# Kernel optimization log

Measured on AMD Instinct MI355X. Metric: run time of the kernel, lower is better.

The kernel has to match this reference:

```python
import jax, jax.numpy as jnp
from jax import lax

D_MODEL = 1024
BATCH = 8
SEQ = 4096
DEPTH = 1
DEC_BATCH = 8
DEC_SEQ = 32

CHUNK = 64
EPS = 1e-6
GLA_HEADS = 4
GLA_DK = 128
GLA_DV = 256
GLA_RANK = 16
GLA_TAU = 16.0
SWA_HEADS = 16
SWA_KV_HEADS = 2
SWA_HD = 64
SWA_GROUP = SWA_HEADS // SWA_KV_HEADS
WINDOW = 128
WIN_CHUNKS = WINDOW // CHUNK
D_FF = 2816

GLA_QK_W = GLA_HEADS * GLA_DK
GLA_V_W = GLA_HEADS * GLA_DV
SWA_Q_W = SWA_HEADS * SWA_HD
SWA_KV_W = SWA_KV_HEADS * SWA_HD
SPLITS = (GLA_QK_W, GLA_QK_W, GLA_V_W, GLA_V_W, GLA_RANK,
          SWA_Q_W, SWA_KV_W, SWA_KV_W, D_MODEL, D_MODEL)
IN_W = sum(SPLITS)


def rmsnorm(x, g):
    xf = x.astype(jnp.float32)
    y = xf * lax.rsqrt(jnp.mean(xf * xf, axis=-1, keepdims=True) + EPS)
    return (y * g.astype(jnp.float32)).astype(x.dtype)


def half_swiglu(x, norm_g, w_in, w_out):
    h = rmsnorm(x, norm_g)
    gate, up = jnp.split(h @ w_in, 2, axis=-1)
    return x + 0.5 * ((jax.nn.silu(gate) * up) @ w_out)


def in_projection(h, w_in):
    idx, off = [], 0
    for s in SPLITS[:-1]:
        off += s
        idx.append(off)
    return jnp.split(h @ w_in, idx, axis=-1)


def gla_features(q, k, v, glr, w_gate_up, b_gate):
    B, T, _ = q.shape
    def heads(a, d):
        return a.reshape(B, T, GLA_HEADS, d).transpose(0, 2, 1, 3)
    q = heads(q, GLA_DK) * (GLA_DK ** -0.5)
    k = heads(k, GLA_DK)
    v = heads(v, GLA_DV)
    logit = (glr @ w_gate_up + b_gate).astype(jnp.float32)
    log_alpha = heads(jax.nn.log_sigmoid(logit) / GLA_TAU, GLA_DK)
    return q, k, v, log_alpha


def gla_block(S, q, k, v, la):
    q, k, v = (a.astype(jnp.float32) for a in (q, k, v))
    L = q.shape[2]
    b = jnp.cumsum(la, axis=2)
    causal = jnp.arange(L)[:, None] >= jnp.arange(L)[None, :]
    diff = b[:, :, :, None, :] - b[:, :, None, :, :]
    decay = jnp.exp(jnp.where(causal[None, None, :, :, None], diff, -jnp.inf))
    A = jnp.einsum('bhtd,bhsd,bhtsd->bhts', q, k, decay)
    o = A @ v + jnp.einsum('bhtd,bhde->bhte', q * jnp.exp(b), S)
    bL = b[:, :, -1:, :]
    S_new = jnp.exp(bL[:, :, 0, :])[..., None] * S + \
        jnp.einsum('bhsd,bhse->bhde', k * jnp.exp(bL - b), v)
    return S_new, o


def gla_prompt(q, k, v, la):
    B, H, S, _ = q.shape
    nc = S // CHUNK
    def blocks(a):
        return a.reshape(B, H, nc, CHUNK, a.shape[-1]).transpose(2, 0, 1, 3, 4)
    S0 = jnp.zeros((B, H, GLA_DK, GLA_DV), jnp.float32)
    S_fin, o = lax.scan(lambda s, c: gla_block(s, *c), S0,
                        (blocks(q), blocks(k), blocks(v), blocks(la)))
    o = o.transpose(1, 2, 0, 3, 4).reshape(B, H, S, GLA_DV)
    return o, S_fin


def sink_softmax(s, sinks):
    sk = sinks.astype(jnp.float32).reshape(SWA_KV_HEADS, SWA_GROUP)[:, :, None, None]
    m = jnp.maximum(jnp.max(s, axis=-1, keepdims=True), sk)
    p = jnp.exp(s - m)
    return p / (jnp.sum(p, axis=-1, keepdims=True) + jnp.exp(sk - m))


def swa_prompt(q, k, v, sinks):
    B, S, _ = q.shape
    nc = S // CHUNK
    nk = (WIN_CHUNKS + 1) * CHUNK
    pad = WIN_CHUNKS * CHUNK
    q = q.reshape(B, nc, CHUNK, SWA_KV_HEADS, SWA_GROUP, SWA_HD)
    k = k.reshape(B, S, SWA_KV_HEADS, SWA_HD)
    v = v.reshape(B, S, SWA_KV_HEADS, SWA_HD)
    def band(a):
        ap = jnp.pad(a, ((0, 0), (pad, 0), (0, 0), (0, 0)))
        ap = ap.reshape(B, nc + WIN_CHUNKS, CHUNK, SWA_KV_HEADS, SWA_HD)
        return jnp.concatenate([ap[:, i:i + nc] for i in range(WIN_CHUNKS + 1)], axis=2)
    kb, vb = band(k), band(v)
    key_pos = (jnp.arange(nc) * CHUNK)[:, None] - pad + jnp.arange(nk)[None, :]
    valid = key_pos >= 0
    s = jnp.einsum('bcqkgd,bcjkd->bckgqj', q, kb).astype(jnp.float32) * (SWA_HD ** -0.5)
    s = jnp.where(valid[None, :, None, None, None, :], s, -jnp.inf)
    p = sink_softmax(s, sinks)
    o = jnp.einsum('bckgqj,bcjkd->bcqkgd', p.astype(vb.dtype), vb).reshape(B, S, SWA_Q_W)
    return o, k[:, -WINDOW:], v[:, -WINDOW:]


def swa_sample(q, k, v, sinks, cache_k, cache_v):
    B, T, _ = q.shape
    q = q.reshape(B, T, SWA_KV_HEADS, SWA_GROUP, SWA_HD)
    k_all = jnp.concatenate([cache_k.astype(k.dtype), k.reshape(B, T, SWA_KV_HEADS, SWA_HD)], axis=1)
    v_all = jnp.concatenate([cache_v.astype(v.dtype), v.reshape(B, T, SWA_KV_HEADS, SWA_HD)], axis=1)
    s = jnp.einsum('bqkgd,bjkd->bkgqj', q, k_all).astype(jnp.float32) * (SWA_HD ** -0.5)
    p = sink_softmax(s, sinks)
    o = jnp.einsum('bkgqj,bjkd->bqkgd', p.astype(v_all.dtype), v_all).reshape(B, T, SWA_Q_W)
    n = cache_k.shape[1]
    return o, k_all[:, -n:], v_all[:, -n:]


def token_mixing(x, norm_g, w_in, w_gate_up, b_gate, gla_norm_g, sinks,
                 w_br_gla, w_br_swa, w_out, state_gla=None, cache_k=None, cache_v=None):
    B, T, _ = x.shape
    h = rmsnorm(x, norm_g)
    gq, gk, gv, gr, glr, sq, sk, sv, gate_gla, gate_swa = in_projection(h, w_in)
    q, k, v, la = gla_features(gq, gk, gv, glr, w_gate_up, b_gate)
    if state_gla is None:
        o_gla, s_gla = gla_prompt(q, k, v, la)
    else:
        s_gla, o_gla = gla_block(state_gla.astype(jnp.float32), q, k, v, la)
    o_gla = rmsnorm(o_gla, gla_norm_g).astype(h.dtype)
    o_gla = o_gla.transpose(0, 2, 1, 3).reshape(B, T, GLA_V_W) * jax.nn.silu(gr)
    if cache_k is None:
        o_swa, k_keep, v_keep = swa_prompt(sq, sk, sv, sinks)
    else:
        o_swa, k_keep, v_keep = swa_sample(sq, sk, sv, sinks, cache_k, cache_v)
    merged = jax.nn.sigmoid(gate_gla) * (o_gla @ w_br_gla) + jax.nn.sigmoid(gate_swa) * (o_swa @ w_br_swa)
    return x + merged @ w_out, s_gla, k_keep, v_keep


def macaron_layer(x, ffn1, mix, ffn2, state_gla=None, cache_k=None, cache_v=None):
    x = half_swiglu(x, *ffn1)
    x, s_gla, k_keep, v_keep = token_mixing(x, *mix, state_gla=state_gla, cache_k=cache_k, cache_v=cache_v)
    x = half_swiglu(x, *ffn2)
    return x, s_gla, k_keep, v_keep


def setup_inputs(seed: int = 0) -> dict:
    key = jax.random.key(seed)
    ks = jax.random.split(key, 24)
    f32 = jnp.float32
    def nrm(k, shape, scale):
        return jax.random.normal(k, shape, f32) * scale
    L = DEPTH
    return {
        "x_prompt": nrm(ks[0], (BATCH, SEQ, D_MODEL), 1.0),
        "x_sample": nrm(ks[1], (DEC_BATCH, DEC_SEQ, D_MODEL), 1.0),
        "state_gla": nrm(ks[2], (L, DEC_BATCH, GLA_HEADS, GLA_DK, GLA_DV), 1.0),
        "cache_swa_k": nrm(ks[3], (L, DEC_BATCH, WINDOW, SWA_KV_HEADS, SWA_HD), 1.0),
        "cache_swa_v": nrm(ks[4], (L, DEC_BATCH, WINDOW, SWA_KV_HEADS, SWA_HD), 1.0),
        "norm_ffn1": 1.0 + nrm(ks[5], (L, D_MODEL), 0.02),
        "w_ffn1_in": nrm(ks[6], (L, D_MODEL, 2 * D_FF), D_MODEL ** -0.5),
        "w_ffn1_out": nrm(ks[7], (L, D_FF, D_MODEL), D_FF ** -0.5),
        "norm_mix": 1.0 + nrm(ks[8], (L, D_MODEL), 0.02),
        "w_in": nrm(ks[9], (L, D_MODEL, IN_W), D_MODEL ** -0.5),
        "w_gla_gate_up": nrm(ks[10], (L, GLA_RANK, GLA_QK_W), GLA_RANK ** -0.5),
        "b_gla_gate": nrm(ks[11], (L, GLA_QK_W), 0.1),
        "gla_norm": 1.0 + nrm(ks[12], (L, GLA_DV), 0.02),
        "swa_sinks": nrm(ks[13], (L, SWA_HEADS), 0.5),
        "w_branch_gla": nrm(ks[14], (L, GLA_V_W, D_MODEL), GLA_V_W ** -0.5),
        "w_branch_swa": nrm(ks[15], (L, SWA_Q_W, D_MODEL), SWA_Q_W ** -0.5),
        "w_out": nrm(ks[16], (L, D_MODEL, D_MODEL), D_MODEL ** -0.5),
        "norm_ffn2": 1.0 + nrm(ks[17], (L, D_MODEL), 0.02),
        "w_ffn2_in": nrm(ks[18], (L, D_MODEL, 2 * D_FF), D_MODEL ** -0.5),
        "w_ffn2_out": nrm(ks[19], (L, D_FF, D_MODEL), D_FF ** -0.5),
        "norm_final": 1.0 + nrm(ks[20], (D_MODEL,), 0.02),
    }


def reference(x_prompt, x_sample, state_gla, cache_swa_k, cache_swa_v,
              norm_ffn1, w_ffn1_in, w_ffn1_out, norm_mix, w_in, w_gla_gate_up, b_gla_gate,
              gla_norm, swa_sinks, w_branch_gla, w_branch_swa, w_out,
              norm_ffn2, w_ffn2_in, w_ffn2_out, norm_final):
    yp, ys = x_prompt, x_sample
    sg_p, sk_p, sv_p, sg_s, sk_s, sv_s = [], [], [], [], [], []
    for l in range(DEPTH):
        ffn1 = (norm_ffn1[l], w_ffn1_in[l], w_ffn1_out[l])
        mix = (norm_mix[l], w_in[l], w_gla_gate_up[l], b_gla_gate[l], gla_norm[l], swa_sinks[l],
               w_branch_gla[l], w_branch_swa[l], w_out[l])
        ffn2 = (norm_ffn2[l], w_ffn2_in[l], w_ffn2_out[l])
        yp, g_p, k_p, v_p = macaron_layer(yp, ffn1, mix, ffn2)
        ys, g_s, k_s, v_s = macaron_layer(ys, ffn1, mix, ffn2, state_gla[l], cache_swa_k[l], cache_swa_v[l])
        sg_p.append(g_p); sk_p.append(k_p); sv_p.append(v_p)
        sg_s.append(g_s); sk_s.append(k_s); sv_s.append(v_s)
    y_prompt = rmsnorm(yp, norm_final)
    y_sample = rmsnorm(ys, norm_final)
    return (y_prompt, y_sample,
            jnp.stack(sg_p), jnp.stack(sk_p), jnp.stack(sv_p),
            jnp.stack(sg_s), jnp.stack(sk_s), jnp.stack(sv_s))
```

## Files before the change

### kernel.hip

```cpp
#include <hip/hip_runtime.h>
#include <hip/hip_cooperative_groups.h>
#include <cstdio>
#include <cstdint>
namespace cg = cooperative_groups;


constexpr int D = 1024, NB = 8, SEQ = 4096, DEC_T = 32;
constexpr int MP = NB * SEQ, MS = NB * DEC_T, M = MP + MS;
constexpr int FF = 2816;
constexpr int GH = 4, GDK = 128, GDV = 256, GRANK = 16;
constexpr int SH = 16, SKV = 2, SHD = 64, WINDOW = 128;
constexpr float EPS = 1e-6f;
constexpr float LOG2E = 1.4426950408889634f;
constexpr int NA = 18 * 256;
constexpr int NBP = 8 * 256;
constexpr int S_GQ = 0, S_GK = 512, S_GV = 1024, S_GR = 2048, S_GLR = 3072, S_SQ = 3088, S_SK = 4112, S_SV = 4240, S_GG = 4368, S_GS = 5392, IN_W = 6416;

constexpr size_t O_Y = 0;
constexpr size_t O_SGP = (size_t)M * D;
constexpr size_t O_CKP = O_SGP + (size_t)NB * GH * GDK * GDV;
constexpr size_t O_CVP = O_CKP + (size_t)NB * WINDOW * SKV * SHD;
constexpr size_t O_SGS = O_CVP + (size_t)NB * WINDOW * SKV * SHD;
constexpr size_t O_CKS = O_SGS + (size_t)NB * GH * GDK * GDV;
constexpr size_t O_CVS = O_CKS + (size_t)NB * WINDOW * SKV * SHD;
constexpr size_t O_END = O_CVS + (size_t)NB * WINDOW * SKV * SHD;

constexpr size_t MiB = 1u << 20;
constexpr size_t R1 = (size_t)M * D * 2;
constexpr size_t WS_CTL = 0;
constexpr size_t WS_W1T = 1 * MiB;
constexpr size_t WS_W1OT = WS_W1T + (size_t)2 * FF * D * 2;
constexpr size_t WS_WAT = WS_W1OT + (size_t)D * FF * 2;
constexpr size_t WS_WBT = WS_WAT + (size_t)NA * D * 2;
constexpr size_t WS_WBRT = WS_WBT + (size_t)NBP * D * 2;
constexpr size_t WS_WOUTT = WS_WBRT + (size_t)D * 2 * D * 2;
constexpr size_t WS_W2T = WS_WOUTT + (size_t)D * D * 2;
constexpr size_t WS_W2OT = WS_W2T + (size_t)2 * FF * D * 2;
constexpr size_t WS_SSQ0 = WS_W2OT + (size_t)D * FF * 2;
constexpr size_t SSQ_BYTES = (size_t)M * 16 * 4;
constexpr size_t WS_SSQA = WS_SSQ0 + SSQ_BYTES;
constexpr size_t WS_SSQB = WS_SSQA + SSQ_BYTES;
constexpr int NUNIT_G = NB * 64 * GH + NB * GH;
constexpr size_t SSQS_BYTES = (size_t)MS * 64 * 4;
constexpr size_t WS_SSQ0S = WS_SSQB + SSQ_BYTES, WS_SSQAS = WS_SSQ0S + SSQS_BYTES, WS_SSQBS = WS_SSQAS + SSQS_BYTES;
constexpr size_t WS_GDEC = WS_SSQBS + SSQS_BYTES;
constexpr size_t WS_XB = (WS_GDEC + (size_t)NUNIT_G * 128 * 4 + 4095) & ~(size_t)4095;
constexpr size_t WS_T0 = WS_XB + R1;
constexpr size_t WS_T1 = WS_T0 + R1;
constexpr size_t WS_T2 = WS_T1 + R1;
constexpr size_t WS_T7 = WS_T2 + R1;
constexpr size_t WS_T8 = WS_T7 + R1;
constexpr size_t WS_SKV = WS_T8 + R1;
constexpr size_t WS_ABUF = WS_SKV + (size_t)M * 256 * 2;
constexpr size_t WS_GLR = WS_ABUF + (size_t)M * 256 * 2;
constexpr size_t WS_XSLOT = (WS_GLR + (size_t)M * 16 * 4 + 4095) & ~(size_t)4095;
constexpr size_t WS_END = WS_XSLOT + (size_t)(MP / 256) * 256 * 4 * 4;
constexpr int CW_PAN = 13312, CW_PAN_STRIDE = 16, CW_G3 = 8192;
constexpr size_t WS_ACT = WS_T0;
static_assert((size_t)M * FF * 2 <= 5 * R1, "act overlay");
static_assert(WS_END <= 512 * MiB, "workspace map must fit 512 MiB");

constexpr int RING_BYTES = 131072;
constexpr int PHASE_LDS = 155648;
constexpr int MISC_OFF = PHASE_LDS + 320;
constexpr int LDS_BYTES = 159744;
constexpr int NWAVES = 8;

#define GAS __attribute__((address_space(1)))
#define LAS __attribute__((address_space(3)))
typedef unsigned short bf16;
typedef unsigned v4u __attribute__((ext_vector_type(4)));
typedef unsigned v2u __attribute__((ext_vector_type(2)));
typedef float f32x4 __attribute__((ext_vector_type(4)));
typedef float f32x16 __attribute__((ext_vector_type(16)));
typedef short bf16x8 __attribute__((ext_vector_type(8)));
typedef float f32x2_t __attribute__((ext_vector_type(2)));
typedef __bf16 bf16x2_t __attribute__((ext_vector_type(2)));
#define LDS_WAIT() asm volatile("s_waitcnt lgkmcnt(0)" ::: "memory")
#define VM_WAIT() asm volatile("s_waitcnt vmcnt(0)" ::: "memory")
#define LDS_BAR() do { asm volatile("s_waitcnt lgkmcnt(0)" ::: "memory"); __builtin_amdgcn_s_barrier(); asm volatile("" ::: "memory"); } while (0)
__device__ __forceinline__ unsigned pk2(float lo, float hi) { f32x2_t v = {lo, hi}; bf16x2_t b = __builtin_convertvector(v, bf16x2_t); return __builtin_bit_cast(unsigned, b); }
__device__ __forceinline__ unsigned short f2bf(float f) { return (unsigned short)(pk2(f, 0.f) & 0xffffu); }
__device__ __forceinline__ float bf2f(unsigned short b) { return __uint_as_float((unsigned)b << 16); }
__device__ __forceinline__ float bflo(unsigned w) { return __uint_as_float(w << 16); }
__device__ __forceinline__ float bfhi(unsigned w) { return __uint_as_float(w & 0xffff0000u); }
__device__ __forceinline__ float fast_exp2(float x) { return __builtin_amdgcn_exp2f(x); }
__device__ __forceinline__ float fast_exp(float x) { return __builtin_amdgcn_exp2f(x * LOG2E); }
__device__ __forceinline__ float fast_rcp(float x) { return __builtin_amdgcn_rcpf(x); }
__device__ __forceinline__ float sigmoidf_(float x) { return fast_rcp(1.0f + fast_exp(-x)); }
__device__ __forceinline__ float siluf_(float x) { return x * sigmoidf_(x); }
// ... 44 lines not shown
    }
};

typedef f32x4 Acc[2][2][4][2];

struct EpiSwiglu {
    static constexpr bool PERM = true, FUSED = false;
    bf16_t* O; const float* ssqp;
    __device__ __forceinline__ bool keep(const Unit&) const { return false; }
    __device__ __forceinline__ void operator()(Acc& acc, const Unit& u, int wr, int wc, int fr, int fq) const {
        const int row0 = u.pm * BM + wr * 64 + fr, col0 = u.pn * HALF + wc * 32 + 8 * fq;
        float rsa[2][4]; rows_rstd(rsa, ssqp, row0, fq);
#pragma unroll
        for (int ai = 0; ai < 2; ++ai)
#pragma unroll
            for (int m = 0; m < 4; ++m) {
                const int row = row0 + ai * HALF + m * 16; const float rs = rsa[ai][m];
                float o[8];
#pragma unroll
                for (int n = 0; n < 2; ++n)
#pragma unroll
                    for (int j = 0; j < 4; ++j) { const float g = acc[ai][0][m][n][j] * rs, up = acc[ai][1][m][n][j] * rs; o[n * 4 + j] = siluf_(g) * up; }
                u32x4 w; w.x = pk2(o[0], o[1]); w.y = pk2(o[2], o[3]); w.z = pk2(o[4], o[5]); w.w = pk2(o[6], o[7]);
                *(u32x4*)(O + (size_t)row * FF + col0) = w;
            }
    }
};
template <bool RES_BF16> struct EpiResid {
    static constexpr bool PERM = true, FUSED = false;
    const float* res_f32; bf16_t* XBo; float* ssqp; float alpha;
    __device__ __forceinline__ bool keep(const Unit&) const { return false; }
    __device__ __forceinline__ void operator()(Acc& acc, const Unit& u, int wr, int wc, int fr, int fq) const {
        const int col0 = u.pn * BM + wc * 32 + 8 * fq;
#pragma unroll
        for (int ai = 0; ai < 2; ++ai)
#pragma unroll
            for (int m = 0; m < 4; ++m) {
                const int row = u.pm * BM + ai * HALF + wr * 64 + m * 16 + fr;
                float ss = 0.f;
#pragma unroll
                for (int bj = 0; bj < 2; ++bj) {
                    const size_t off = (size_t)row * D + col0 + bj * HALF;
                    f32x4 r0, r1;
                    if (RES_BF16) { const u32x4 rb = *(const u32x4*)(XBo + off); r0 = (f32x4){bflo(rb.x), bfhi(rb.x), bflo(rb.y), bfhi(rb.y)}; r1 = (f32x4){bflo(rb.z), bfhi(rb.z), bflo(rb.w), bfhi(rb.w)}; }
                    else { r0 = *(const f32x4*)(res_f32 + off); r1 = *(const f32x4*)(res_f32 + off + 4); }
                    const f32x4 v0 = r0 + acc[ai][bj][m][0] * alpha, v1 = r1 + acc[ai][bj][m][1] * alpha;
                    u32x4 w; w.x = pk2(v0[0], v0[1]); w.y = pk2(v0[2], v0[3]); w.z = pk2(v1[0], v1[1]); w.w = pk2(v1[2], v1[3]); *(u32x4*)(XBo + off) = w;
                    ss += (v0[0] * v0[0] + v0[1] * v0[1]) + (v0[2] * v0[2] + v0[3] * v0[3]) + (v1[0] * v1[0] + v1[1] * v1[1]) + (v1[2] * v1[2] + v1[3] * v1[3]);
                }
                ss += __shfl_xor(ss, 16); ss += __shfl_xor(ss, 32);
                if (ssqp && fq == 0) ssqp[(size_t)row * 16 + u.pn * 4 + wc] = ss;
                if (m & 1) asm volatile("" ::: "memory");
            }
    }
};
struct EpiProjA {
    static constexpr bool PERM = true, FUSED = false;
    bf16_t *QK, *V, *SQ, *GR, *SKVb; float* GLR; float* out; const float* ssqp;
    __device__ __forceinline__ bool keep(const Unit&) const { return false; }
    __device__ __forceinline__ void operator()(Acc& acc, const Unit& u, int wr, int wc, int fr, int fq) const {
        const int pn = u.pn;
        bf16_t* dst; int ld = D, cbase; float scale = 1.f; int mode = 0;
        if (pn < 4) { dst = QK; cbase = pn * BM; if (pn < 2) scale = 0.08838834764831845f; }
        else if (pn < 8) { dst = V; cbase = (pn - 4) * BM; }
        else if (pn < 12) { dst = SQ; cbase = (pn - 8) * BM; scale = 0.125f * LOG2E; }
        else if (pn < 16) { dst = GR; cbase = (pn - 12) * BM; mode = 1; }
        else if (pn == 16) { dst = SKVb; ld = 256; cbase = 0; mode = 2; }
        else { dst = SKVb; cbase = 0; mode = 3; }
        float rsa[2][4]; rows_rstd(rsa, ssqp, u.pm * BM + wr * 64 + fr, fq);
#pragma unroll
        for (int ai = 0; ai < 2; ++ai)
#pragma unroll
            for (int m = 0; m < 4; ++m) {
                const int row = u.pm * BM + ai * HALF + wr * 64 + m * 16 + fr; const float rs = rsa[ai][m] * scale;
#pragma unroll
                for (int bj = 0; bj < 2; ++bj) {
                    const int within = bj * HALF + wc * 32 + 8 * fq;
                    f32x4 v0 = acc[ai][bj][m][0] * rs, v1 = acc[ai][bj][m][1] * rs;
                    if (mode == 3) { if (within < GRANK) { *(f32x4*)(GLR + (size_t)row * 16 + within) = v0; *(f32x4*)(GLR + (size_t)row * 16 + within + 4) = v1; } continue; }
                    if (mode == 1) {
#pragma unroll
                        for (int j = 0; j < 4; ++j) { v0[j] = siluf_(v0[j]); v1[j] = siluf_(v1[j]); }
                    }
                    u32x4 w; w.x = pk2(v0[0], v0[1]); w.y = pk2(v0[2], v0[3]); w.z = pk2(v1[0], v1[1]); w.w = pk2(v1[2], v1[3]);
                    *(u32x4*)(dst + (size_t)row * ld + cbase + within) = w;
// ... 9 lines not shown
};
struct EpiProjB {
    static constexpr bool PERM = true, FUSED = false;
    bf16_t *R, *SS; const float* ssqp;
    __device__ __forceinline__ bool keep(const Unit&) const { return false; }
    __device__ __forceinline__ void operator()(Acc& acc, const Unit& u, int wr, int wc, int fr, int fq) const {
        const int row0 = u.pm * BM + wr * 64 + fr, col0 = u.pn * HALF + wc * 32 + 8 * fq;
        float rsa[2][4]; rows_rstd(rsa, ssqp, row0, fq);
#pragma unroll
        for (int ai = 0; ai < 2; ++ai)
#pragma unroll
            for (int m = 0; m < 4; ++m) {
                const int row = row0 + ai * HALF + m * 16; const float rs = rsa[ai][m];
                float r[8], ss[8];
#pragma unroll
                for (int n = 0; n < 2; ++n)
#pragma unroll
                    for (int j = 0; j < 4; ++j) { const float eg = fast_exp(-acc[ai][0][m][n][j] * rs), es = fast_exp(-acc[ai][1][m][n][j] * rs);
                        ss[n * 4 + j] = fast_rcp(1.0f + es); r[n * 4 + j] = (1.0f + es) * fast_rcp(1.0f + eg); }
                u32x4 w; w.x = pk2(r[0], r[1]); w.y = pk2(r[2], r[3]); w.z = pk2(r[4], r[5]); w.w = pk2(r[6], r[7]);
                *(u32x4*)(R + (size_t)row * D + col0) = w;
                w.x = pk2(ss[0], ss[1]); w.y = pk2(ss[2], ss[3]); w.z = pk2(ss[4], ss[5]); w.w = pk2(ss[6], ss[7]);
                *(u32x4*)(SS + (size_t)row * D + col0) = w;
            }
    }
};
struct EpiBranch {
    static constexpr bool PERM = true, FUSED = false;
    const bf16_t *R, *SS; bf16_t* O;
    __device__ __forceinline__ bool keep(const Unit& u) const { return u.sub == 0; }
    __device__ __forceinline__ void operator()(Acc& acc, const Unit& u, int wr, int wc, int fr, int fq) const {
        const int col0 = u.pn * BM + wc * 32 + 8 * fq;
        const bf16_t* G = u.sub == 0 ? R : SS;
#pragma unroll
        for (int ai = 0; ai < 2; ++ai)
#pragma unroll
            for (int m = 0; m < 4; ++m) {
                const int row = u.pm * BM + ai * HALF + wr * 64 + m * 16 + fr;
#pragma unroll
                for (int bj = 0; bj < 2; ++bj) {
                    const size_t off = (size_t)row * D + col0 + bj * HALF;
                    const u32x4 s = *(const u32x4*)(G + off);
                    const float gv[8] = {bflo(s.x), bfhi(s.x), bflo(s.y), bfhi(s.y), bflo(s.z), bfhi(s.z), bflo(s.w), bfhi(s.w)};
                    if (u.sub == 0) {
#pragma unroll
                        for (int j = 0; j < 4; ++j) { acc[ai][bj][m][0][j] *= gv[j]; acc[ai][bj][m][1][j] *= gv[4 + j]; }
                    } else {
                        float o[8];
#pragma unroll
                        for (int j = 0; j < 4; ++j) { o[j] = acc[ai][bj][m][0][j] * gv[j]; o[4 + j] = acc[ai][bj][m][1][j] * gv[4 + j]; }
                        u32x4 w; w.x = pk2(o[0], o[1]); w.y = pk2(o[2], o[3]); w.z = pk2(o[4], o[5]); w.w = pk2(o[6], o[7]);
                        *(u32x4*)(O + off) = w;
                    }
                }
            }
    }
};
constexpr int EX_OFF = 131072;
struct EpiFinal {
    static constexpr bool PERM = true, FUSED = true;
    const bf16_t* XBr; float* Y; const float* gfin; unsigned* xslot; unsigned* cnt; float alpha;
    __device__ __forceinline__ bool keep(const Unit&) const { return false; }
    __device__ __forceinline__ void fused(Acc& acc, const Unit& u, int wr, int wc, int fr, int fq, PG8_LAS unsigned char* lds, int wid, int lane) const {
        PG8_LAS float* P = (PG8_LAS float*)(lds + EX_OFF); PG8_LAS float* Sx = (PG8_LAS float*)(lds + EX_OFF + 4096);
        const int col0 = u.pn * BM + wc * 32 + 8 * fq;
#pragma unroll
        for (int ai = 0; ai < 2; ++ai)
#pragma unroll
            for (int m = 0; m < 4; ++m) {
                const int lr = ai * HALF + wr * 64 + m * 16 + fr; const size_t grow = (size_t)(u.pm * BM + lr) * D;
                float ss = 0.f;
#pragma unroll
                for (int bj = 0; bj < 2; ++bj) {
                    const u32x4 rb = *(const u32x4*)(XBr + grow + col0 + bj * HALF);
                    const f32x4 r0 = {bflo(rb.x), bfhi(rb.x), bflo(rb.y), bfhi(rb.y)}, r1 = {bflo(rb.z), bfhi(rb.z), bflo(rb.w), bfhi(rb.w)};
                    const f32x4 v0 = r0 + acc[ai][bj][m][0] * alpha, v1 = r1 + acc[ai][bj][m][1] * alpha;
                    acc[ai][bj][m][0] = v0; acc[ai][bj][m][1] = v1;
                    ss += (v0[0] * v0[0] + v0[1] * v0[1]) + (v0[2] * v0[2] + v0[3] * v0[3]) + (v1[0] * v1[0] + v1[1] * v1[1]) + (v1[2] * v1[2] + v1[3] * v1[3]);
                }
                ss += __shfl_xor(ss, 16); ss += __shfl_xor(ss, 32);
                if (fq == 0) P[lr * 4 + wc] = ss;
                if (m & 1) asm volatile("" ::: "memory");
            }
        asm volatile("s_waitcnt lgkmcnt(0)" ::: "memory"); __builtin_amdgcn_s_barrier(); asm volatile("" ::: "memory");
        const int row = wid * 32 + (lane & 31);
        if (lane < 32) {
            const float s4 = (P[row * 4 + 0] + P[row * 4 + 1]) + (P[row * 4 + 2] + P[row * 4 + 3]);
            __hip_atomic_store(xslot + ((size_t)(u.pm * BM + row) * 4 + u.pn), __float_as_uint(s4), __ATOMIC_RELAXED, __HIP_MEMORY_SCOPE_AGENT);
        }
        asm volatile("s_waitcnt vmcnt(0)" ::: "memory");
        if (lane == 0) __hip_atomic_fetch_add(cnt + CW_PAN_STRIDE * u.pm, 1u, __ATOMIC_RELAXED, __HIP_MEMORY_SCOPE_AGENT);
        if (wid == 0) {
            unsigned spins = 0;
            while ((unsigned)__builtin_amdgcn_readfirstlane((int)__hip_atomic_load(cnt + CW_PAN_STRIDE * u.pm, __ATOMIC_RELAXED, __HIP_MEMORY_SCOPE_AGENT)) < 32u) { __builtin_amdgcn_s_sleep(2); if (++spins > (1u << 24)) break; }
            __builtin_amdgcn_fence(__ATOMIC_ACQUIRE, "agent");
        }
        asm volatile("s_waitcnt vmcnt(0) lgkmcnt(0)" ::: "memory"); __builtin_amdgcn_s_barrier(); asm volatile("" ::: "memory");
        if (lane < 32) {
            const unsigned* sl = xslot + (size_t)(u.pm * BM + row) * 4; float t = 0.f;
#pragma unroll
            for (int q = 0; q < 4; ++q) t += __uint_as_float(__hip_atomic_load(sl + q, __ATOMIC_RELAXED, __HIP_MEMORY_SCOPE_AGENT));
            Sx[row] = __builtin_amdgcn_rsqf(t * (1.0f / D) + EPS);
        }
        asm volatile("s_waitcnt lgkmcnt(0)" ::: "memory"); __builtin_amdgcn_s_barrier(); asm volatile("" ::: "memory");
        f32x4 gv[2][2];
#pragma unroll
        for (int bj = 0; bj < 2; ++bj) { gv[bj][0] = *(const f32x4*)(gfin + col0 + bj * HALF); gv[bj][1] = *(const f32x4*)(gfin + col0 + bj * HALF + 4); }
#pragma unroll
        for (int ai = 0; ai < 2; ++ai)
#pragma unroll
            for (int m = 0; m < 4; ++m) {
                const int lr = ai * HALF + wr * 64 + m * 16 + fr; const size_t grow = (size_t)(u.pm * BM + lr) * D; const float rs = Sx[lr];
#pragma unroll
                for (int bj = 0; bj < 2; ++bj) {
                    *(f32x4*)(Y + grow + col0 + bj * HALF) = acc[ai][bj][m][0] * rs * gv[bj][0];
// ... 764 lines not shown
        float r[4], ss[4];
#pragma unroll
        for (int j = 0; j < 4; ++j) { const float eg = fast_exp(-c[0][j] * rs), es = fast_exp(-c[1][j] * rs); ss[j] = fast_rcp(1.0f + es); r[j] = (1.0f + es) * fast_rcp(1.0f + eg); }
        v2u w; w.x = pk2(r[0], r[1]); w.y = pk2(r[2], r[3]); *(v2u*)(R + (size_t)m * D + n0 + 4 * fq) = w;
        w.x = pk2(ss[0], ss[1]); w.y = pk2(ss[2], ss[3]); *(v2u*)(SS + (size_t)m * D + n0 + 4 * fq) = w;
    }
}
__device__ __forceinline__ void sg_branch(const Args& a, Frame& F) {
    const int gw = F.vcu * NWAVES + F.wave, NGW = F.G * NWAVES, fr = F.lane & 15, fq = F.lane >> 4;
    unsigned char* ws = a.ws;
    const bf16* Wt = (const bf16*)(ws + WS_WBRT);
    const bf16* GG = (const bf16*)(ws + WS_T0); const bf16* GS = (const bf16*)(ws + WS_T7); bf16* O = (bf16*)(ws + WS_T8);
    LAS f32x4* xch = (LAS f32x4*)F.lds;
    for (int it = gw; it < 2 * 16 * (D / 16); it += NGW) {
        const int id = it >> 1, kh = it & 1;
        const int mb = id & 15, nb = id >> 4, m = MP + mb * 16 + fr, n0 = 16 * nb + 4 * fq;
        const bf16* Asrc = (const bf16*)(ws + (kh ? WS_T2 : WS_T1));
        const bf16* bp[1] = {Wt + (size_t)(16 * nb + fr) * (2 * D) + kh * D + 8 * fq};
        f32x4 c[1] = {{0.f, 0.f, 0.f, 0.f}};
        sg_kloop<1>(c, Asrc + (size_t)m * D + 8 * fq, bp, D);
        __syncthreads();
        if (kh) xch[(F.wave >> 1) * 64 + F.lane] = c[0];
        __syncthreads();
        if (!kh) {
            const f32x4 cb = xch[(F.wave >> 1) * 64 + F.lane];
            const v2u g = *(const v2u*)(GG + (size_t)m * D + n0), sv = *(const v2u*)(GS + (size_t)m * D + n0);
            const float rr[4] = {bflo(g.x), bfhi(g.x), bflo(g.y), bfhi(g.y)}, ss[4] = {bflo(sv.x), bfhi(sv.x), bflo(sv.y), bfhi(sv.y)};
            v2u w; w.x = pk2((c[0][0] * rr[0] + cb[0]) * ss[0], (c[0][1] * rr[1] + cb[1]) * ss[1]); w.y = pk2((c[0][2] * rr[2] + cb[2]) * ss[2], (c[0][3] * rr[3] + cb[3]) * ss[3]);
            *(v2u*)(O + (size_t)m * D + n0) = w;
        }
    }
}

__device__ __forceinline__ void g3_rows4(bf16* OG, const bf16* GR, int lane, int m0, int mstride, int mend) {
    v4u ov[4][2], gv4[4][2];
#pragma unroll
    for (int r = 0; r < 4; ++r) { const int m = m0 + r * mstride; if (m < mend) {
        ov[r][0] = *(const v4u*)(OG + (size_t)m * D + 16 * lane); ov[r][1] = *(const v4u*)(OG + (size_t)m * D + 16 * lane + 8);
        gv4[r][0] = *(const v4u*)(GR + (size_t)m * D + 16 * lane); gv4[r][1] = *(const v4u*)(GR + (size_t)m * D + 16 * lane + 8); } }
#pragma unroll
    for (int r = 0; r < 4; ++r) { const int m = m0 + r * mstride; if (m < mend) {
        const v4u o0 = ov[r][0], o1 = ov[r][1], g0 = gv4[r][0], g1 = gv4[r][1];
        float ovf[16] = {bflo(o0.x), bfhi(o0.x), bflo(o0.y), bfhi(o0.y), bflo(o0.z), bfhi(o0.z), bflo(o0.w), bfhi(o0.w), bflo(o1.x), bfhi(o1.x), bflo(o1.y), bfhi(o1.y), bflo(o1.z), bfhi(o1.z), bflo(o1.w), bfhi(o1.w)};
        const float gvf[16] = {bflo(g0.x), bfhi(g0.x), bflo(g0.y), bfhi(g0.y), bflo(g0.z), bfhi(g0.z), bflo(g0.w), bfhi(g0.w), bflo(g1.x), bfhi(g1.x), bflo(g1.y), bfhi(g1.y), bflo(g1.z), bfhi(g1.z), bflo(g1.w), bfhi(g1.w)};
        float ss = 0.f;
#pragma unroll
        for (int j = 0; j < 16; ++j) ss += ovf[j] * ovf[j];
        ss += __shfl_xor(ss, 1); ss += __shfl_xor(ss, 2); ss += __shfl_xor(ss, 4); ss += __shfl_xor(ss, 8);
        const float rs = __builtin_amdgcn_rsqf(ss * (1.0f / GDV) + EPS);
#pragma unroll
        for (int j = 0; j < 16; ++j) ovf[j] = ovf[j] * rs * gvf[j];
        v4u w0, w1;
        w0.x = pk2(ovf[0], ovf[1]); w0.y = pk2(ovf[2], ovf[3]); w0.z = pk2(ovf[4], ovf[5]); w0.w = pk2(ovf[6], ovf[7]);
        w1.x = pk2(ovf[8], ovf[9]); w1.y = pk2(ovf[10], ovf[11]); w1.z = pk2(ovf[12], ovf[13]); w1.w = pk2(ovf[14], ovf[15]);
        *(v4u*)(OG + (size_t)m * D + 16 * lane) = w0; *(v4u*)(OG + (size_t)m * D + 16 * lane + 8) = w1; } }
}

template <int K> __device__ __forceinline__ void run_phase(const Args& args, LAS unsigned char* ldsp) {
    Frame F;
    { int t = threadIdx.x; asm volatile("" : "+v"(t)); F.tid = t; }
    F.lds = ldsp; F.lane = F.tid & 63; F.wave = __builtin_amdgcn_readfirstlane(F.tid >> 6);
    F.G = gridDim.x; { const int bx = blockIdx.x; F.vcu = (F.G % 8 == 0) ? (bx % 8) * (F.G / 8) + bx / 8 : bx; }
    F.out = args.out; F.ws = args.ws;
    unsigned char* ws = args.ws;
    const int gw = F.vcu * NWAVES + F.wave, NGW = F.G * NWAVES;
    bf16* XB = (bf16*)(ws + WS_XB); bf16* ACT = (bf16*)(ws + WS_ACT);
    float* X = args.out + O_Y;
    (void)gw; (void)NGW; (void)XB; (void)ACT; (void)X;
    if constexpr (K == 0) { p0_prologue(args, F); }
    if constexpr (K == 1) {
        pg8::Gemm g{XB, XB, (const bf16*)(ws + WS_W1T), D, D, D, 1}; pg8::StaticOrder S; S.init(MP / 256, 2 * FF / 256, 1, F.G, (int)blockIdx.x);
        pg8::EpiSwiglu E{ACT, (const float*)(ws + WS_SSQ0)};
        pg8::gemm_phase<pg8::EpiSwiglu, true>(F.lds, g, S, E);
        sg_swiglu(args, F, (const bf16*)(ws + WS_W1T), (const float*)(ws + WS_SSQ0S));
    }
    if constexpr (K == 2) {
        pg8::Gemm g{ACT, ACT, (const bf16*)(ws + WS_W1OT), FF, FF, FF, 1}; pg8::StaticOrder S; S.init(MP / 256, D / 256, 1, F.G, (int)blockIdx.x);
        pg8::EpiResid<true> E{nullptr, XB, (float*)(ws + WS_SSQA), 0.5f};
        pg8::gemm_phase<pg8::EpiResid<true>, true>(F.lds, g, S, E);
        sg_resid(args, F, ACT, FF, (const bf16*)(ws + WS_W1OT), FF, nullptr, 0.5f, (float*)(ws + WS_SSQAS));
    }
    if constexpr (K == 3) {
        pg8::Gemm g{XB, XB, (const bf16*)(ws + WS_WAT), D, D, D, 1}; pg8::StaticOrder S; S.init(MP / 256, NA / 256, 1, F.G, (int)blockIdx.x);
        pg8::EpiProjA E{(bf16*)(ws + WS_T0), (bf16*)(ws + WS_T1), (bf16*)(ws + WS_T2), (bf16*)(ws + WS_T8), (bf16*)(ws + WS_SKV), (float*)(ws + WS_GLR), args.out, (const float*)(ws + WS_SSQA)};
        pg8::gemm_phase<pg8::EpiProjA, true>(F.lds, g, S, E);
        sg_proj(args, F);
    }
    if constexpr (K == 4) {
#define G1_SEQ(u) ((u) < NB * 64 * GH ? (u) >> 8 : NB + (((u) - NB * 64 * GH) >> 2))
#define G1_CHK(u) ((u) < NB * 64 * GH ? ((u) >> 2) & 63 : 0)
// ... 28 lines not shown
    if constexpr (K == 12) {
        constexpr int NSWA_P = NB * 64 * SKV;
        unsigned* qhead = (unsigned*)(ws + WS_CTL) + 12288;
        volatile LAS unsigned* qslot = (volatile LAS unsigned*)(F.lds + MISC_OFF) + 16;
        unsigned t0 = 0, t1 = 0;
        if (F.tid == 0) { t0 = __hip_atomic_fetch_add(qhead, 1u, __ATOMIC_RELAXED, __HIP_MEMORY_SCOPE_AGENT); t1 = __hip_atomic_fetch_add(qhead, 1u, __ATOMIC_RELAXED, __HIP_MEMORY_SCOPE_AGENT); qslot[0] = t0; qslot[1] = t1; }
        __syncthreads();
        int u = (int)qslot[0], u1 = (int)qslot[1];
        SwaRegs RA, RB;
        if (u < NSWA_P) swa_p_load(RA, args, u, F.tid);
        while (u < NSWA_P) {
            unsigned tn = 0;
            if (F.tid == 0) tn = __hip_atomic_fetch_add(qhead, 1u, __ATOMIC_RELAXED, __HIP_MEMORY_SCOPE_AGENT);
            if (u1 < NSWA_P) swa_p_load(RB, args, u1, F.tid);
            swa_p_compute(RA, args, F, u);
            if (F.tid == 0) qslot[2] = tn;
            LDS_BAR();
            const int u2 = (int)qslot[2];
            if (u1 >= NSWA_P) break;
            if (F.tid == 0) tn = __hip_atomic_fetch_add(qhead, 1u, __ATOMIC_RELAXED, __HIP_MEMORY_SCOPE_AGENT);
            if (u2 < NSWA_P) swa_p_load(RA, args, u2, F.tid);
            swa_p_compute(RB, args, F, u1);
            if (F.tid == 0) qslot[3] = tn;
            LDS_BAR();
            u = u2; u1 = (int)qslot[3];
        }
        if (F.vcu & 1) {
            LDS_BAR();
            LAS float* scr = (LAS float*)(F.lds + F.wave * 16384);
            for (int l = (F.vcu >> 1) * NWAVES + F.wave; l < P0_NLATE; l += (F.G >> 1) * NWAVES) p0_weight_item(args, P0_NEARLY + l, scr, F.lane);
        }
    }
    if constexpr (K == 6) {
        for (int m0 = MP + gw; m0 < M; m0 += 4 * NGW) g3_rows4((bf16*)(ws + WS_T1), (const bf16*)(ws + WS_T8), F.lane, m0, NGW, M);
        __syncthreads();
        pg8::Gemm g{XB, XB, (const bf16*)(ws + WS_WBT), D, D, D, 1}; pg8::StaticOrder S; S.init(MP / 256, NBP / 256, 1, F.G, (int)blockIdx.x);
        pg8::EpiProjB E{(bf16*)(ws + WS_T0), (bf16*)(ws + WS_T7), (const float*)(ws + WS_SSQA)};
        pg8::gemm_phase<pg8::EpiProjB, true>(F.lds, g, S, E);
        sg_gates(args, F);
    }
    if constexpr (K == 7) {
        pg8::Gemm g{(const bf16*)(ws + WS_T1), (const bf16*)(ws + WS_T2), (const bf16*)(ws + WS_WBRT), D, 2 * D, D, 2}; pg8::StaticOrder S; S.init(MP / 256, D / 256, 2, F.G, (int)blockIdx.x);
        { pg8::Unit u0, u1; const bool has0 = S.next(0, u0), has1 = S.next(2, u1);
          if (has0) {
              for (int k = 0; k < 2; ++k) { const int base = u0.pm * 256 + u0.pn * 64 + F.wave * 8 + 4 * k; g3_rows4((bf16*)(ws + WS_T1), (const bf16*)(ws + WS_T8), F.lane, base, 1, base + 4); }
              if (has1) for (int k = 0; k < 2; ++k) { const int base = u1.pm * 256 + u1.pn * 64 + F.wave * 8 + 4 * k; g3_rows4((bf16*)(ws + WS_T1), (const bf16*)(ws + WS_T8), F.lane, base, 1, base + 4); }
              asm volatile("s_waitcnt vmcnt(0)" ::: "memory");
              __syncthreads();
              if (F.tid == 0) {
                  unsigned* cnt = (unsigned*)(ws + WS_CTL) + CW_G3 + CW_PAN_STRIDE * u0.pm;
                  __builtin_amdgcn_fence(__ATOMIC_RELEASE, "agent");
                  asm volatile("s_waitcnt vmcnt(0)" ::: "memory");
                  __hip_atomic_fetch_add(cnt, 1u, __ATOMIC_RELAXED, __HIP_MEMORY_SCOPE_AGENT);
                  unsigned spins = 0;
                  while (__hip_atomic_load(cnt, __ATOMIC_RELAXED, __HIP_MEMORY_SCOPE_AGENT) < 4u) { __builtin_amdgcn_s_sleep(2); if (++spins > (1u << 24)) break; }
                  __builtin_amdgcn_fence(__ATOMIC_ACQUIRE, "agent");
                  asm volatile("s_waitcnt vmcnt(0)" ::: "memory");
              }
              __syncthreads();
          } }
        pg8::EpiBranch E{(const bf16*)(ws + WS_T0), (const bf16*)(ws + WS_T7), (bf16*)(ws + WS_T8)};
        pg8::gemm_phase<pg8::EpiBranch, true>(F.lds, g, S, E);
        sg_branch(args, F);
    }
    if constexpr (K == 8) {
        pg8::Gemm g{(const bf16*)(ws + WS_T8), (const bf16*)(ws + WS_T8), (const bf16*)(ws + WS_WOUTT), D, D, D, 1}; pg8::StaticOrder S; S.init(MP / 256, D / 256, 1, F.G, (int)blockIdx.x);
        pg8::EpiResid<true> E{nullptr, XB, (float*)(ws + WS_SSQB), 1.0f};
        pg8::gemm_phase<pg8::EpiResid<true>, true>(F.lds, g, S, E);
        sg_resid(args, F, (const bf16*)(ws + WS_T8), D, (const bf16*)(ws + WS_WOUTT), D, nullptr, 1.0f, (float*)(ws + WS_SSQBS));
    }
    if constexpr (K == 9) {
        pg8::Gemm g{XB, XB, (const bf16*)(ws + WS_W2T), D, D, D, 1}; pg8::StaticOrder S; S.init(MP / 256, 2 * FF / 256, 1, F.G, (int)blockIdx.x);
        pg8::EpiSwiglu E{ACT, (const float*)(ws + WS_SSQB)};
        pg8::gemm_phase<pg8::EpiSwiglu, true>(F.lds, g, S, E);
        sg_swiglu(args, F, (const bf16*)(ws + WS_W2T), (const float*)(ws + WS_SSQBS));
    }
    if constexpr (K == 10) {
        pg8::Gemm g{ACT, ACT, (const bf16*)(ws + WS_W2OT), FF, FF, FF, 1}; pg8::StaticOrder S; S.init(MP / 256, D / 256, 1, F.G, (int)blockIdx.x);
        pg8::EpiFinal E{XB, X, args.in[20], (unsigned*)(ws + WS_XSLOT), (unsigned*)(ws + WS_CTL) + CW_PAN, 0.5f};
        pg8::gemm_phase<pg8::EpiFinal, true>(F.lds, g, S, E);
        sg_resid(args, F, ACT, FF, (const bf16*)(ws + WS_W2OT), FF, nullptr, 0.5f, nullptr);
    }
    if constexpr (K == 11) {
        const f32x4* gf = (const f32x4*)args.in[20];
        f32x4 g4[4];
#pragma unroll
        for (int q = 0; q < 4; ++q) g4[q] = gf[4 * F.lane + q];
        for (int m0 = MP + gw; m0 < M; m0 += 4 * NGW) {
            v4u xv[4][2];
#pragma unroll
            for (int r = 0; r < 4; ++r) { const int m = m0 + r * NGW; if (m < M) { xv[r][0] = *(const v4u*)(XB + (size_t)m * D + 16 * F.lane); xv[r][1] = *(const v4u*)(XB + (size_t)m * D + 16 * F.lane + 8); } }
#pragma unroll
            for (int r = 0; r < 4; ++r) { const int m = m0 + r * NGW; if (m < M) {
// ... 52 lines not shown
```

Baseline: 2.037 ms.

## Move GLA output norm into phase 6 and batch epilogue residual loads

The per-row GLA output RMSNorm×gate pass (g3) used to be split: decode rows ran in phase 6, while prompt rows ran inside phase 7, each covered by a per-panel atomic counter spin-wait before the branch GEMM. Now all rows, prompt and decode, are normalized in phase 6 before the existing phase boundary, so the spin-wait and the counter region are removed. The residual, branch and fused epilogues also issue all their residual or gate global loads up front into registers, with precomputed base offsets, instead of loading inside the loop. This raises register pressure in the epilogues and gives up the overlap of the norm pass with the start of the branch GEMM.

```diff
diff --git a/kernel.hip b/kernel.hip
--- a/kernel.hip
+++ b/kernel.hip
@@ -55,7 +55,7 @@
 constexpr size_t WS_GLR = WS_ABUF + (size_t)M * 256 * 2;
 constexpr size_t WS_XSLOT = (WS_GLR + (size_t)M * 16 * 4 + 4095) & ~(size_t)4095;
 constexpr size_t WS_END = WS_XSLOT + (size_t)(MP / 256) * 256 * 4 * 4;
-constexpr int CW_PAN = 13312, CW_PAN_STRIDE = 16, CW_G3 = 8192;
+constexpr int CW_PAN = 13312, CW_PAN_STRIDE = 16;
 constexpr size_t WS_ACT = WS_T0;
 static_assert((size_t)M * FF * 2 <= 5 * R1, "act overlay");
 static_assert(WS_END <= 512 * MiB, "workspace map must fit 512 MiB");
@@ -166,6 +166,16 @@
     __device__ __forceinline__ bool keep(const Unit&) const { return false; }
     __device__ __forceinline__ void operator()(Acc& acc, const Unit& u, int wr, int wc, int fr, int fq) const {
         const int col0 = u.pn * BM + wc * 32 + 8 * fq;
+        const char* rbase = (const char*)XBo + (size_t)u.pm * BM * D * 2; const unsigned loff = (unsigned)((wr * 64 + fr) * D + col0) * 2u;
+        u32x4 rb[2][4][2];
+        if (RES_BF16) {
+#pragma unroll
+            for (int ai = 0; ai < 2; ++ai)
+#pragma unroll
+                for (int m = 0; m < 4; ++m)
+#pragma unroll
+                    for (int bj = 0; bj < 2; ++bj) rb[ai][m][bj] = *(const u32x4*)(rbase + (size_t)((ai * HALF + m * 16) * D + bj * HALF) * 2 + loff);
+        }
 #pragma unroll
         for (int ai = 0; ai < 2; ++ai)
 #pragma unroll
@@ -176,15 +186,16 @@
                 for (int bj = 0; bj < 2; ++bj) {
                     const size_t off = (size_t)row * D + col0 + bj * HALF;
                     f32x4 r0, r1;
-                    if (RES_BF16) { const u32x4 rb = *(const u32x4*)(XBo + off); r0 = (f32x4){bflo(rb.x), bfhi(rb.x), bflo(rb.y), bfhi(rb.y)}; r1 = (f32x4){bflo(rb.z), bfhi(rb.z), bflo(rb.w), bfhi(rb.w)}; }
+                    if (RES_BF16) { const u32x4 q = rb[ai][m][bj]; r0 = (f32x4){bflo(q.x), bfhi(q.x), bflo(q.y), bfhi(q.y)}; r1 = (f32x4){bflo(q.z), bfhi(q.z), bflo(q.w), bfhi(q.w)}; }
                     else { r0 = *(const f32x4*)(res_f32 + off); r1 = *(const f32x4*)(res_f32 + off + 4); }
                     const f32x4 v0 = r0 + acc[ai][bj][m][0] * alpha, v1 = r1 + acc[ai][bj][m][1] * alpha;
-                    u32x4 w; w.x = pk2(v0[0], v0[1]); w.y = pk2(v0[2], v0[3]); w.z = pk2(v1[0], v1[1]); w.w = pk2(v1[2], v1[3]); *(u32x4*)(XBo + off) = w;
+                    u32x4 w; w.x = pk2(v0[0], v0[1]); w.y = pk2(v0[2], v0[3]); w.z = pk2(v1[0], v1[1]); w.w = pk2(v1[2], v1[3]);
+                    *(u32x4*)((char*)rbase + (size_t)((ai * HALF + m * 16) * D + bj * HALF) * 2 + loff) = w;
                     ss += (v0[0] * v0[0] + v0[1] * v0[1]) + (v0[2] * v0[2] + v0[3] * v0[3]) + (v1[0] * v1[0] + v1[1] * v1[1]) + (v1[2] * v1[2] + v1[3] * v1[3]);
                 }
                 ss += __shfl_xor(ss, 16); ss += __shfl_xor(ss, 32);
                 if (ssqp && fq == 0) ssqp[(size_t)row * 16 + u.pn * 4 + wc] = ss;
-                if (m & 1) asm volatile("" ::: "memory");
+                if (!RES_BF16 && (m & 1)) asm volatile("" ::: "memory");
             }
     }
 };
@@ -260,15 +271,22 @@
     __device__ __forceinline__ void operator()(Acc& acc, const Unit& u, int wr, int wc, int fr, int fq) const {
         const int col0 = u.pn * BM + wc * 32 + 8 * fq;
         const bf16_t* G = u.sub == 0 ? R : SS;
+        const size_t tbase = (size_t)u.pm * BM * D * 2; const unsigned loff = (unsigned)((wr * 64 + fr) * D + col0) * 2u;
+        const char* gbase = (const char*)G + tbase; char* obase = (char*)O + tbase;
+        u32x4 gq[2][4][2];
 #pragma unroll
         for (int ai = 0; ai < 2; ++ai)
 #pragma unroll
+            for (int m = 0; m < 4; ++m)
+#pragma unroll
+                for (int bj = 0; bj < 2; ++bj) gq[ai][m][bj] = *(const u32x4*)(gbase + (size_t)((ai * HALF + m * 16) * D + bj * HALF) * 2 + loff);
+#pragma unroll
+        for (int ai = 0; ai < 2; ++ai)
+#pragma unroll
             for (int m = 0; m < 4; ++m) {
-                const int row = u.pm * BM + ai * HALF + wr * 64 + m * 16 + fr;
 #pragma unroll
                 for (int bj = 0; bj < 2; ++bj) {
-                    const size_t off = (size_t)row * D + col0 + bj * HALF;
-                    const u32x4 s = *(const u32x4*)(G + off);
+                    const u32x4 s = gq[ai][m][bj];
                     const float gv[8] = {bflo(s.x), bfhi(s.x), bflo(s.y), bfhi(s.y), bflo(s.z), bfhi(s.z), bflo(s.w), bfhi(s.w)};
                     if (u.sub == 0) {
 #pragma unroll
@@ -278,7 +296,7 @@
 #pragma unroll
                         for (int j = 0; j < 4; ++j) { o[j] = acc[ai][bj][m][0][j] * gv[j]; o[4 + j] = acc[ai][bj][m][1][j] * gv[4 + j]; }
                         u32x4 w; w.x = pk2(o[0], o[1]); w.y = pk2(o[2], o[3]); w.z = pk2(o[4], o[5]); w.w = pk2(o[6], o[7]);
-                        *(u32x4*)(O + off) = w;
+                        *(u32x4*)(obase + (size_t)((ai * HALF + m * 16) * D + bj * HALF) * 2 + loff) = w;
                     }
                 }
             }
@@ -292,15 +310,23 @@
     __device__ __forceinline__ void fused(Acc& acc, const Unit& u, int wr, int wc, int fr, int fq, PG8_LAS unsigned char* lds, int wid, int lane) const {
         PG8_LAS float* P = (PG8_LAS float*)(lds + EX_OFF); PG8_LAS float* Sx = (PG8_LAS float*)(lds + EX_OFF + 4096);
         const int col0 = u.pn * BM + wc * 32 + 8 * fq;
+        const char* rbase = (const char*)XBr + (size_t)u.pm * BM * D * 2; const unsigned loff = (unsigned)((wr * 64 + fr) * D + col0) * 2u;
+        u32x4 rq[2][4][2];
 #pragma unroll
         for (int ai = 0; ai < 2; ++ai)
 #pragma unroll
+            for (int m = 0; m < 4; ++m)
+#pragma unroll
+                for (int bj = 0; bj < 2; ++bj) rq[ai][m][bj] = *(const u32x4*)(rbase + (size_t)((ai * HALF + m * 16) * D + bj * HALF) * 2 + loff);
+#pragma unroll
+        for (int ai = 0; ai < 2; ++ai)
+#pragma unroll
             for (int m = 0; m < 4; ++m) {
-                const int lr = ai * HALF + wr * 64 + m * 16 + fr; const size_t grow = (size_t)(u.pm * BM + lr) * D;
+                const int lr = ai * HALF + wr * 64 + m * 16 + fr;
                 float ss = 0.f;
 #pragma unroll
                 for (int bj = 0; bj < 2; ++bj) {
-                    const u32x4 rb = *(const u32x4*)(XBr + grow + col0 + bj * HALF);
+                    const u32x4 rb = rq[ai][m][bj];
                     const f32x4 r0 = {bflo(rb.x), bfhi(rb.x), bflo(rb.y), bfhi(rb.y)}, r1 = {bflo(rb.z), bfhi(rb.z), bflo(rb.w), bfhi(rb.w)};
                     const f32x4 v0 = r0 + acc[ai][bj][m][0] * alpha, v1 = r1 + acc[ai][bj][m][1] * alpha;
                     acc[ai][bj][m][0] = v0; acc[ai][bj][m][1] = v1;
@@ -308,7 +334,6 @@
                 }
                 ss += __shfl_xor(ss, 16); ss += __shfl_xor(ss, 32);
                 if (fq == 0) P[lr * 4 + wc] = ss;
-                if (m & 1) asm volatile("" ::: "memory");
             }
         asm volatile("s_waitcnt lgkmcnt(0)" ::: "memory"); __builtin_amdgcn_s_barrier(); asm volatile("" ::: "memory");
         const int row = wid * 32 + (lane & 31);
@@ -1139,30 +1164,6 @@
     }
 }
 
-__device__ __forceinline__ void g3_rows4(bf16* OG, const bf16* GR, int lane, int m0, int mstride, int mend) {
-    v4u ov[4][2], gv4[4][2];
-#pragma unroll
-    for (int r = 0; r < 4; ++r) { const int m = m0 + r * mstride; if (m < mend) {
-        ov[r][0] = *(const v4u*)(OG + (size_t)m * D + 16 * lane); ov[r][1] = *(const v4u*)(OG + (size_t)m * D + 16 * lane + 8);
-        gv4[r][0] = *(const v4u*)(GR + (size_t)m * D + 16 * lane); gv4[r][1] = *(const v4u*)(GR + (size_t)m * D + 16 * lane + 8); } }
-#pragma unroll
-    for (int r = 0; r < 4; ++r) { const int m = m0 + r * mstride; if (m < mend) {
-        const v4u o0 = ov[r][0], o1 = ov[r][1], g0 = gv4[r][0], g1 = gv4[r][1];
-        float ovf[16] = {bflo(o0.x), bfhi(o0.x), bflo(o0.y), bfhi(o0.y), bflo(o0.z), bfhi(o0.z), bflo(o0.w), bfhi(o0.w), bflo(o1.x), bfhi(o1.x), bflo(o1.y), bfhi(o1.y), bflo(o1.z), bfhi(o1.z), bflo(o1.w), bfhi(o1.w)};
-        const float gvf[16] = {bflo(g0.x), bfhi(g0.x), bflo(g0.y), bfhi(g0.y), bflo(g0.z), bfhi(g0.z), bflo(g0.w), bfhi(g0.w), bflo(g1.x), bfhi(g1.x), bflo(g1.y), bfhi(g1.y), bflo(g1.z), bfhi(g1.z), bflo(g1.w), bfhi(g1.w)};
-        float ss = 0.f;
-#pragma unroll
-        for (int j = 0; j < 16; ++j) ss += ovf[j] * ovf[j];
-        ss += __shfl_xor(ss, 1); ss += __shfl_xor(ss, 2); ss += __shfl_xor(ss, 4); ss += __shfl_xor(ss, 8);
-        const float rs = __builtin_amdgcn_rsqf(ss * (1.0f / GDV) + EPS);
-#pragma unroll
-        for (int j = 0; j < 16; ++j) ovf[j] = ovf[j] * rs * gvf[j];
-        v4u w0, w1;
-        w0.x = pk2(ovf[0], ovf[1]); w0.y = pk2(ovf[2], ovf[3]); w0.z = pk2(ovf[4], ovf[5]); w0.w = pk2(ovf[6], ovf[7]);
-        w1.x = pk2(ovf[8], ovf[9]); w1.y = pk2(ovf[10], ovf[11]); w1.z = pk2(ovf[12], ovf[13]); w1.w = pk2(ovf[14], ovf[15]);
-        *(v4u*)(OG + (size_t)m * D + 16 * lane) = w0; *(v4u*)(OG + (size_t)m * D + 16 * lane + 8) = w1; } }
-}
-
 template <int K> __device__ __forceinline__ void run_phase(const Args& args, LAS unsigned char* ldsp) {
     Frame F;
     { int t = threadIdx.x; asm volatile("" : "+v"(t)); F.tid = t; }
@@ -1257,7 +1258,30 @@
         }
     }
     if constexpr (K == 6) {
-        for (int m0 = MP + gw; m0 < M; m0 += 4 * NGW) g3_rows4((bf16*)(ws + WS_T1), (const bf16*)(ws + WS_T8), F.lane, m0, NGW, M);
+        bf16* OG = (bf16*)(ws + WS_T1); const bf16* GR = (const bf16*)(ws + WS_T8);
+        for (int m0 = gw; m0 < M; m0 += 4 * NGW) {
+            v4u ov[4][2], gv4[4][2];
+#pragma unroll
+            for (int r = 0; r < 4; ++r) { const int m = m0 + r * NGW; if (m < M) {
+                ov[r][0] = *(const v4u*)(OG + (size_t)m * D + 16 * F.lane); ov[r][1] = *(const v4u*)(OG + (size_t)m * D + 16 * F.lane + 8);
+                gv4[r][0] = *(const v4u*)(GR + (size_t)m * D + 16 * F.lane); gv4[r][1] = *(const v4u*)(GR + (size_t)m * D + 16 * F.lane + 8); } }
+#pragma unroll
+            for (int r = 0; r < 4; ++r) { const int m = m0 + r * NGW; if (m < M) {
+                const v4u o0 = ov[r][0], o1 = ov[r][1], g0 = gv4[r][0], g1 = gv4[r][1];
+                float ovf[16] = {bflo(o0.x), bfhi(o0.x), bflo(o0.y), bfhi(o0.y), bflo(o0.z), bfhi(o0.z), bflo(o0.w), bfhi(o0.w), bflo(o1.x), bfhi(o1.x), bflo(o1.y), bfhi(o1.y), bflo(o1.z), bfhi(o1.z), bflo(o1.w), bfhi(o1.w)};
+                const float gvf[16] = {bflo(g0.x), bfhi(g0.x), bflo(g0.y), bfhi(g0.y), bflo(g0.z), bfhi(g0.z), bflo(g0.w), bfhi(g0.w), bflo(g1.x), bfhi(g1.x), bflo(g1.y), bfhi(g1.y), bflo(g1.z), bfhi(g1.z), bflo(g1.w), bfhi(g1.w)};
+                float ss = 0.f;
+#pragma unroll
+                for (int j = 0; j < 16; ++j) ss += ovf[j] * ovf[j];
+                ss += __shfl_xor(ss, 1); ss += __shfl_xor(ss, 2); ss += __shfl_xor(ss, 4); ss += __shfl_xor(ss, 8);
+                const float rs = __builtin_amdgcn_rsqf(ss * (1.0f / GDV) + EPS);
+#pragma unroll
+                for (int j = 0; j < 16; ++j) ovf[j] = ovf[j] * rs * gvf[j];
+                v4u w0, w1;
+                w0.x = pk2(ovf[0], ovf[1]); w0.y = pk2(ovf[2], ovf[3]); w0.z = pk2(ovf[4], ovf[5]); w0.w = pk2(ovf[6], ovf[7]);
+                w1.x = pk2(ovf[8], ovf[9]); w1.y = pk2(ovf[10], ovf[11]); w1.z = pk2(ovf[12], ovf[13]); w1.w = pk2(ovf[14], ovf[15]);
+                *(v4u*)(OG + (size_t)m * D + 16 * F.lane) = w0; *(v4u*)(OG + (size_t)m * D + 16 * F.lane + 8) = w1; } }
+        }
         __syncthreads();
         pg8::Gemm g{XB, XB, (const bf16*)(ws + WS_WBT), D, D, D, 1}; pg8::StaticOrder S; S.init(MP / 256, NBP / 256, 1, F.G, (int)blockIdx.x);
         pg8::EpiProjB E{(bf16*)(ws + WS_T0), (bf16*)(ws + WS_T7), (const float*)(ws + WS_SSQA)};
@@ -1266,24 +1290,6 @@
     }
     if constexpr (K == 7) {
         pg8::Gemm g{(const bf16*)(ws + WS_T1), (const bf16*)(ws + WS_T2), (const bf16*)(ws + WS_WBRT), D, 2 * D, D, 2}; pg8::StaticOrder S; S.init(MP / 256, D / 256, 2, F.G, (int)blockIdx.x);
-        { pg8::Unit u0, u1; const bool has0 = S.next(0, u0), has1 = S.next(2, u1);
-          if (has0) {
-              for (int k = 0; k < 2; ++k) { const int base = u0.pm * 256 + u0.pn * 64 + F.wave * 8 + 4 * k; g3_rows4((bf16*)(ws + WS_T1), (const bf16*)(ws + WS_T8), F.lane, base, 1, base + 4); }
-              if (has1) for (int k = 0; k < 2; ++k) { const int base = u1.pm * 256 + u1.pn * 64 + F.wave * 8 + 4 * k; g3_rows4((bf16*)(ws + WS_T1), (const bf16*)(ws + WS_T8), F.lane, base, 1, base + 4); }
-              asm volatile("s_waitcnt vmcnt(0)" ::: "memory");
-              __syncthreads();
-              if (F.tid == 0) {
-                  unsigned* cnt = (unsigned*)(ws + WS_CTL) + CW_G3 + CW_PAN_STRIDE * u0.pm;
-                  __builtin_amdgcn_fence(__ATOMIC_RELEASE, "agent");
-                  asm volatile("s_waitcnt vmcnt(0)" ::: "memory");
-                  __hip_atomic_fetch_add(cnt, 1u, __ATOMIC_RELAXED, __HIP_MEMORY_SCOPE_AGENT);
-                  unsigned spins = 0;
-                  while (__hip_atomic_load(cnt, __ATOMIC_RELAXED, __HIP_MEMORY_SCOPE_AGENT) < 4u) { __builtin_amdgcn_s_sleep(2); if (++spins > (1u << 24)) break; }
-                  __builtin_amdgcn_fence(__ATOMIC_ACQUIRE, "agent");
-                  asm volatile("s_waitcnt vmcnt(0)" ::: "memory");
-              }
-              __syncthreads();
-          } }
         pg8::EpiBranch E{(const bf16*)(ws + WS_T0), (const bf16*)(ws + WS_T7), (bf16*)(ws + WS_T8)};
         pg8::gemm_phase<pg8::EpiBranch, true>(F.lds, g, S, E);
         sg_branch(args, F);
```

Measured after the change: 2.021 ms. Within noise of the previous version (-0.8%).
